# Performance work log

Hardware: AMD Instinct MI355X
Metric: run time of the kernel (lower is better)

Reference implementation:

```python
import jax, jax.numpy as jnp
from jax import lax
import numpy as np

D_MODEL = 1024
BATCH = 8
SEQ = 2048
DEPTH = 1
DEC_BATCH = 128
DEC_SEQ = 1

D_CONV = D_MODEL // 2
CONF_KERNEL = 31
N_HEADS = 8
HEAD_K = 128
HEAD_V = 128
QK_DIM = N_HEADS * HEAD_K
V_DIM = N_HEADS * HEAD_V
QKV_DIM = 2 * QK_DIM + V_DIM
SHORT_CONV = 4
CHUNK = 64
D_FF = 4 * D_MODEL
N_MOD = 6
EPS = 1e-6
IN_SIZES = (2 * D_CONV, QKV_DIM, V_DIM, N_HEADS, N_HEADS, D_MODEL, D_MODEL)
IN_OFFSETS = tuple(int(o) for o in np.cumsum(IN_SIZES)[:-1])
D_IN = int(sum(IN_SIZES))


def rms_norm(x, w):
    xf = x.astype(jnp.float32)
    y = xf * lax.rsqrt(jnp.mean(xf * xf, axis=-1, keepdims=True) + EPS)
    return (y * w.astype(jnp.float32)).astype(x.dtype)


def layer_norm(x, w, b):
    xf = x.astype(jnp.float32)
    mu = jnp.mean(xf, axis=-1, keepdims=True)
    xc = xf - mu
    var = jnp.mean(xc * xc, axis=-1, keepdims=True)
    y = xc * lax.rsqrt(var + EPS) * w.astype(jnp.float32) + b.astype(jnp.float32)
    return y.astype(x.dtype)


def l2norm(x):
    return x * lax.rsqrt(jnp.sum(x * x, axis=-1, keepdims=True) + EPS)


def causal_depthwise_conv(x_ext, w):
    c = x_ext.shape[-1]
    return lax.conv_general_dilated(
        x_ext, w.astype(x_ext.dtype)[:, None, :], window_strides=(1,), padding='VALID',
        dimension_numbers=('NWC', 'WIO', 'NWC'), feature_group_count=c)


def gated_delta_rule(q, k, v, g, beta, s0):
    bsz, seqlen, nh, dk = q.shape
    dv = v.shape[-1]
    f32 = jnp.float32
    q = l2norm(q.astype(f32)) * (dk ** -0.5)
    k = l2norm(k.astype(f32))
    v = v.astype(f32)
    g = g.astype(f32)
    beta = beta.astype(f32)
    csz = min(CHUNK, seqlen)
    pad = (-seqlen) % csz
    if pad:
        padf = lambda t: jnp.pad(t, [(0, 0), (0, pad)] + [(0, 0)] * (t.ndim - 2))
        q, k, v, g, beta = padf(q), padf(k), padf(v), padf(g), padf(beta)
    lp = seqlen + pad
    nc = lp // csz
    to_c = lambda t: t.reshape(bsz, nc, csz, nh, t.shape[-1]).transpose(0, 3, 1, 2, 4)
    q, k, v = to_c(q), to_c(k), to_c(v)
    g = g.reshape(bsz, nc, csz, nh).transpose(0, 3, 1, 2)
    beta = beta.reshape(bsz, nc, csz, nh).transpose(0, 3, 1, 2)
    g = jnp.cumsum(g, axis=-1)
    tri_incl = jnp.tril(jnp.ones((csz, csz), dtype=bool))
    tri_strict = jnp.tril(jnp.ones((csz, csz), dtype=bool), -1)
    decay = jnp.exp(jnp.where(tri_incl, g[..., :, None] - g[..., None, :], -jnp.inf))
    k_beta = k * beta[..., None]
    v_beta = v * beta[..., None]
    lower = jnp.where(tri_strict, jnp.einsum('bhncd,bhnsd->bhncs', k_beta, k) * decay, 0.0)
    eye = jnp.eye(csz, dtype=f32)
    t_inv = lax.linalg.triangular_solve(eye + lower, jnp.broadcast_to(eye, lower.shape),
                                        left_side=True, lower=True, unit_diagonal=True)
    value = jnp.einsum('bhncs,bhnsv->bhncv', t_inv, v_beta)
    k_cumdecay = jnp.einsum('bhncs,bhnsd->bhncd', t_inv, k_beta * jnp.exp(g)[..., None])
    attn_intra = jnp.einsum('bhncd,bhnsd->bhncs', q, k) * decay

    def step(s, inp):
        q_c, k_c, val_c, kcd_c, att_c, g_c = inp
        v_new = val_c - jnp.einsum('bhck,bhkv->bhcv', kcd_c, s)
        o_c = (jnp.einsum('bhck,bhkv->bhcv', q_c * jnp.exp(g_c)[..., None], s)
               + jnp.einsum('bhcs,bhsv->bhcv', att_c, v_new))
        g_last = g_c[..., -1]
        s = (s * jnp.exp(g_last)[..., None, None]
             + jnp.einsum('bhck,bhcv->bhkv', k_c * jnp.exp(g_last[..., None] - g_c)[..., None], v_new))
        return s, o_c

    xs = tuple(jnp.moveaxis(t, 2, 0) for t in (q, k, value, k_cumdecay, attn_intra, g))
    s_fin, o = lax.scan(step, s0.astype(f32), xs)
    o = o.transpose(1, 0, 3, 2, 4).reshape(bsz, lp, nh, dv)[:, :seqlen]
    return o, s_fin


def hybrid_layer(x, c, conf_buf, qkv_buf, s0, w_ada, b_ada, norm1_w, w_in, conf_dw_w, conf_dw_b,
                 conf_ln_w, conf_ln_b, w_conf_out, gdn_conv_w, a_log, dt_bias, gdn_norm_w,
                 w_gdn_out, w_o, norm2_w, w_ff1, w_ff2):
    bsz, seqlen, _ = x.shape
    f32 = jnp.float32
    mod = jnp.einsum('bd,de->be', jax.nn.silu(c), w_ada) + b_ada
    shift1, scale1, gate1, shift2, scale2, gate2 = [m[:, None, :] for m in jnp.split(mod, N_MOD, axis=-1)]
    h = rms_norm(x, norm1_w) * (1 + scale1) + shift1
    proj = jnp.einsum('bld,de->ble', h, w_in)
    u_glu, qkv_raw, z, b_raw, a_raw, gate_a, gate_b = jnp.split(proj, IN_OFFSETS, axis=-1)

    glu = u_glu[..., :D_CONV] * jax.nn.sigmoid(u_glu[..., D_CONV:])
    glu_ext = jnp.concatenate([conf_buf.astype(glu.dtype), glu], axis=1)
    new_conf = glu_ext[:, glu_ext.shape[1] - (CONF_KERNEL - 1):]
    a = causal_depthwise_conv(glu_ext, conf_dw_w) + conf_dw_b
    a = jax.nn.silu(layer_norm(a, conf_ln_w, conf_ln_b))
    y_a = jnp.einsum('blc,cd->bld', a, w_conf_out)

    qkv_ext = jnp.concatenate([qkv_buf.astype(qkv_raw.dtype), qkv_raw], axis=1)
    new_qkv = qkv_ext[:, qkv_ext.shape[1] - (SHORT_CONV - 1):]
    qkv = jax.nn.silu(causal_depthwise_conv(qkv_ext, gdn_conv_w))
    q, k, v = jnp.split(qkv, (QK_DIM, 2 * QK_DIM), axis=-1)
    q = q.reshape(bsz, seqlen, N_HEADS, HEAD_K)
    k = k.reshape(bsz, seqlen, N_HEADS, HEAD_K)
    v = v.reshape(bsz, seqlen, N_HEADS, HEAD_V)
    beta = jax.nn.sigmoid(b_raw.astype(f32))
    g = -jnp.exp(a_log.astype(f32)) * jax.nn.softplus(a_raw.astype(f32) + dt_bias.astype(f32))
    o, s_new = gated_delta_rule(q, k, v, g, beta, s0)
    o = rms_norm(o.astype(x.dtype), gdn_norm_w) * jax.nn.silu(z.reshape(bsz, seqlen, N_HEADS, HEAD_V))
    y_b = jnp.einsum('blhv,hvd->bld', o, w_gdn_out.reshape(N_HEADS, HEAD_V, D_MODEL))

    merged = jax.nn.sigmoid(gate_a) * y_a + jax.nn.sigmoid(gate_b) * y_b
    x = x + gate1 * jnp.einsum('bld,de->ble', merged, w_o)

    h2 = rms_norm(x, norm2_w) * (1 + scale2) + shift2
    f = jnp.square(jax.nn.relu(jnp.einsum('bld,df->blf', h2, w_ff1)))
    x = x + gate2 * jnp.einsum('blf,fd->bld', f, w_ff2)
    return x, new_conf, new_qkv, s_new.astype(x.dtype)


def _normal(k, shape, scale):
    return jax.random.normal(k, shape, jnp.float32) * scale


def setup_inputs(seed: int = 0) -> dict:
    key = jax.random.key(seed)
    ks = jax.random.split(key, 32)
    dt = jnp.exp(jax.random.uniform(ks[20], (DEPTH, N_HEADS), jnp.float32, np.log(1e-3), np.log(1e-1)))
    return {
        'x_prompt': _normal(ks[0], (BATCH, SEQ, D_MODEL), 1.0),
        'x_sample': _normal(ks[1], (DEC_BATCH, DEC_SEQ, D_MODEL), 1.0),
        'c_prompt': _normal(ks[2], (BATCH, D_MODEL), 1.0),
        'c_sample': _normal(ks[3], (DEC_BATCH, D_MODEL), 1.0),
        'state_conf_conv': _normal(ks[4], (DEPTH, DEC_BATCH, CONF_KERNEL - 1, D_CONV), 0.5),
        'state_qkv_conv': _normal(ks[5], (DEPTH, DEC_BATCH, SHORT_CONV - 1, QKV_DIM), 1.0),
        'state_delta': _normal(ks[6], (DEPTH, DEC_BATCH, N_HEADS, HEAD_K, HEAD_V), 0.1),
        'w_ada': _normal(ks[7], (DEPTH, D_MODEL, N_MOD * D_MODEL), D_MODEL ** -0.5),
        'b_ada': _normal(ks[8], (DEPTH, N_MOD * D_MODEL), 0.02),
        'norm1_w': 1.0 + _normal(ks[9], (DEPTH, D_MODEL), 0.02),
        'w_in': _normal(ks[10], (DEPTH, D_MODEL, D_IN), D_MODEL ** -0.5),
        'conf_dw_w': _normal(ks[11], (DEPTH, CONF_KERNEL, D_CONV), CONF_KERNEL ** -0.5),
        'conf_dw_b': _normal(ks[12], (DEPTH, D_CONV), 0.02),
        'conf_ln_w': 1.0 + _normal(ks[13], (DEPTH, D_CONV), 0.02),
        'conf_ln_b': _normal(ks[14], (DEPTH, D_CONV), 0.02),
        'w_conf_out': _normal(ks[15], (DEPTH, D_CONV, D_MODEL), D_CONV ** -0.5),
        'gdn_conv_w': _normal(ks[16], (DEPTH, SHORT_CONV, QKV_DIM), SHORT_CONV ** -0.5),
        'a_log': jnp.log(jax.random.uniform(ks[17], (DEPTH, N_HEADS), jnp.float32, 1.0, 16.0)),
        'dt_bias': dt + jnp.log(-jnp.expm1(-dt)),
        'gdn_norm_w': 1.0 + _normal(ks[18], (DEPTH, HEAD_V), 0.02),
        'w_gdn_out': _normal(ks[19], (DEPTH, V_DIM, D_MODEL), V_DIM ** -0.5),
        'w_o': _normal(ks[21], (DEPTH, D_MODEL, D_MODEL), D_MODEL ** -0.5),
        'norm2_w': 1.0 + _normal(ks[22], (DEPTH, D_MODEL), 0.02),
        'w_ff1': _normal(ks[23], (DEPTH, D_MODEL, D_FF), D_MODEL ** -0.5),
        'w_ff2': _normal(ks[24], (DEPTH, D_FF, D_MODEL), D_FF ** -0.5),
        'final_norm_w': 1.0 + _normal(ks[25], (D_MODEL,), 0.02),
    }


def reference(x_prompt, x_sample, c_prompt, c_sample, state_conf_conv, state_qkv_conv, state_delta,
              w_ada, b_ada, norm1_w, w_in, conf_dw_w, conf_dw_b, conf_ln_w, conf_ln_b, w_conf_out,
              gdn_conv_w, a_log, dt_bias, gdn_norm_w, w_gdn_out, w_o, norm2_w, w_ff1, w_ff2,
              final_norm_w):
    bp = x_prompt.shape[0]
    hp, hs = x_prompt, x_sample
    conf_p, qkv_p, delta_p = [], [], []
    conf_s, qkv_s, delta_s = [], [], []
    for l in range(DEPTH):
        lw = (w_ada[l], b_ada[l], norm1_w[l], w_in[l], conf_dw_w[l], conf_dw_b[l], conf_ln_w[l],
              conf_ln_b[l], w_conf_out[l], gdn_conv_w[l], a_log[l], dt_bias[l], gdn_norm_w[l],
              w_gdn_out[l], w_o[l], norm2_w[l], w_ff1[l], w_ff2[l])
        conf0 = jnp.zeros((bp, CONF_KERNEL - 1, D_CONV), x_prompt.dtype)
        qkv0 = jnp.zeros((bp, SHORT_CONV - 1, QKV_DIM), x_prompt.dtype)
        s00 = jnp.zeros((bp, N_HEADS, HEAD_K, HEAD_V), jnp.float32)
        hp, cp, qp, sp = hybrid_layer(hp, c_prompt, conf0, qkv0, s00, *lw)
        hs, cs, qs, ss = hybrid_layer(hs, c_sample, state_conf_conv[l], state_qkv_conv[l], state_delta[l], *lw)
        conf_p.append(cp); qkv_p.append(qp); delta_p.append(sp)
        conf_s.append(cs); qkv_s.append(qs); delta_s.append(ss)
    y_prompt = rms_norm(hp, final_norm_w)
    y_sample = rms_norm(hs, final_norm_w)
    return (y_prompt, y_sample, jnp.stack(conf_p), jnp.stack(qkv_p), jnp.stack(delta_p),
            jnp.stack(conf_s), jnp.stack(qkv_s), jnp.stack(delta_s))
```

## Files before the change

### kernel.hip

```cpp
#include <hip/hip_runtime.h>
#include <stdint.h>
#include <cstdio>

#define DI __device__ __forceinline__
typedef unsigned short u16;
typedef __bf16 bf2_t __attribute__((ext_vector_type(2)));
typedef float f2_t __attribute__((ext_vector_type(2)));
using bf16x8 = __attribute__((ext_vector_type(8))) short;
using f32x16 = __attribute__((ext_vector_type(16))) float;
using f32x4 = __attribute__((ext_vector_type(4))) float;
using u32x4 = __attribute__((ext_vector_type(4))) unsigned;
#define MFMA(a, b, c) __builtin_amdgcn_mfma_f32_32x32x16_bf16((a), (b), (c), 0, 0, 0)

constexpr int R = 16512, RP = 16384, D = 1024, DC = 512, QKV = 3072, NIN = 4096, DFF = 4096;
constexpr float EPS = 1e-6f;
constexpr int LDF = 4160;
constexpr float QSCALE = 0.08838834764831845f;

constexpr size_t OFF_BAR   = 0;
constexpr size_t OFF_MOD   = 16384;
constexpr size_t OFF_GB    = OFF_MOD + 3342336;
constexpr size_t OFF_EGL   = OFF_GB + 1056768;
constexpr size_t OFF_SSQ   = OFF_EGL + 8192;
constexpr size_t OFF_WIN   = OFF_SSQ + 2113536;
// ... 189 lines not shown
#undef SA
#undef SB
#undef STAGE_A
#undef STAGE_B
#undef LDA
#undef LDB
#undef MMA
}
DI void zero_acc(f32x4 (&acc)[2][2][4][2]) {
#pragma unroll
  for (int a = 0; a < 2; ++a)
#pragma unroll
    for (int b = 0; b < 2; ++b)
#pragma unroll
      for (int m = 0; m < 4; ++m)
#pragma unroll
        for (int n = 0; n < 2; ++n) acc[a][b][m][n] = (f32x4){0.f, 0.f, 0.f, 0.f};
}
template <class F> DI void tile_apply(const f32x4 (&acc)[2][2][4][2], int brow, int bcol, F f) {
  int t_ = threadIdx.x;
  asm volatile("" : "+v"(t_));
  const int wid = t_ >> 6, lane = t_ & 63, wr = wid >> 2, wc = wid & 3, fr = lane & 15, fq = lane >> 4;
#pragma unroll
  for (int ai = 0; ai < 2; ++ai)
#pragma unroll
    for (int m = 0; m < 4; ++m) {
      const int row = brow + ai * 128 + wr * 64 + m * 16 + fr;
#pragma unroll
      for (int bj = 0; bj < 2; ++bj)
#pragma unroll
        for (int n = 0; n < 2; ++n) f(row, bcol + bj * 128 + wc * 32 + n * 16 + 4 * fq, acc[ai][bj][m][n]);
      __builtin_amdgcn_sched_barrier(0);
    }
}
constexpr int TLD = 132;
template <class F> DI void tile_epilogue(const f32x4 (&acc)[2][2][4][2], int brow, int bcol, char* shm, F f) {
  int t_ = threadIdx.x;
  asm volatile("" : "+v"(t_));
  const int wid = t_ >> 6, lane = t_ & 63, wr = wid >> 2, wc = wid & 3, fr = lane & 15, fq = lane >> 4;
  float* T = (float*)shm;
#pragma unroll
  for (int bj = 0; bj < 2; ++bj) {
#pragma unroll
    for (int ai = 0; ai < 2; ++ai)
#pragma unroll
      for (int m = 0; m < 4; ++m)
#pragma unroll
        for (int n = 0; n < 2; ++n)
          *(f32x4*)(T + (ai * 128 + wr * 64 + m * 16 + fr) * TLD + wc * 32 + n * 16 + 4 * fq) = acc[ai][bj][m][n];
    __syncthreads();
    const int cg = (t_ & 31) * 4, r0 = t_ >> 5;
#pragma unroll 4
    for (int i = 0; i < 16; ++i) {
      const int rl = r0 + 16 * i;
      const f32x4 v = *(const f32x4*)(T + rl * TLD + cg);
      f(brow + rl, bcol + bj * 128 + cg, v);
    }
    __syncthreads();
  }
}
template <class F> DI void gemm_pass(const u16* A, int lda, const u16* Bt, int ldb, int N, int K, char* shm, F f) {
  const int nN = N >> 8, nunits = 64 * nN;
  for (int u = blockIdx.x; u < nunits; u += gridDim.x) {
    const int pm = u % 64, pn = u / 64;
    f32x4 acc[2][2][4][2];
    zero_acc(acc);
    gemm256(acc, A, lda, Bt, ldb, pm * 256, pn * 256, K, shm);
    tile_epilogue(acc, pm * 256, pn * 256, shm, f);
  }
}
template <int NTL, class CM, class E> DI void skinny(const u16* __restrict__ A, int lda, int row0, int nrows, const u16* __restrict__ Bt, int ldb, int K, CM cm, E epi) {
  int t_ = threadIdx.x;
  asm volatile("" : "+v"(t_));
  const int wid = t_ >> 6, lane = t_ & 63, fr = lane & 15, fq = lane >> 4;
  for (int mt = wid; mt * 16 < nrows; mt += 8) {
    int rr = mt * 16 + fr; const bool valid = rr < nrows; if (!valid) rr = nrows - 1;
    const u16* ap = A + (size_t)(row0 + rr) * lda + 8 * fq;
#pragma unroll
    for (int ntl = 0; ntl < NTL; ++ntl) {
      const u16* bp = Bt + (size_t)cm(ntl * 16 + fr) * ldb + 8 * fq;
      f32x4 acc = {0.f, 0.f, 0.f, 0.f};
#pragma unroll 16
      for (int ks = 0; ks < (K >> 5); ++ks) {
        const bf16x8 a = *(const bf16x8*)(ap + ks * 32);
        const bf16x8 b = *(const bf16x8*)(bp + ks * 32);
        acc = __builtin_amdgcn_mfma_f32_16x16x32_bf16(b, a, acc, 0, 0, 0);
      }
      if (valid) epi(row0 + rr, ntl, fq, acc, lane);
    }
  }
}
DI int map_in(int n) {
  if (n < 1024) { const int pn = n >> 8, c = n & 255; return c < 128 ? (pn * 128 + c) : (512 + pn * 128 + c - 128); }
  return n;
}
DI void phase_convert(const Params& p, char* smem) {
  float* tile = (float*)smem;
  const int tid = threadIdx.x;
  constexpr int NJ = 10;
  constexpr int pre[NJ + 1] = {0, 1024, 1280, 1536, 1792, 1920, 2176, 2432, 3456, 4480, 6016};
  for (int t = blockIdx.x; t < 6016; t += gridDim.x) {
    int j = 0, base = 0;
#pragma unroll
    for (int q = 1; q < NJ; ++q) if (t >= pre[q]) { j = q; base = pre[q]; }
    const int lt = t - base;
    const float* src; int ld, K; u16* dst; int moff = 0; int ldd = 0;
    switch (j) {
      case 0: src = p.w_in; ld = 7184; K = 1024; dst = (u16*)(p.ws + OFF_WIN); break;
      case 1: src = p.w_in; ld = 7184; K = 1024; dst = (u16*)(p.ws + OFF_WZ); moff = 4096; break;
      case 2: src = p.w_in; ld = 7184; K = 1024; dst = (u16*)(p.ws + OFF_WGA); moff = 5136; break;
      case 3: src = p.w_in; ld = 7184; K = 1024; dst = (u16*)(p.ws + OFF_WGB); moff = 6160; break;
      case 4: src = p.w_conf_out; ld = 1024; K = 512; dst = (u16*)(p.ws + OFF_WCONF); break;
      case 5: src = p.w_gdn_out; ld = 1024; K = 1024; dst = (u16*)(p.ws + OFF_WGDN); break;
      case 6: src = p.w_o; ld = 1024; K = 1024; dst = (u16*)(p.ws + OFF_WO); break;
      case 7: src = p.w_ff1; ld = 4096; K = 1024; dst = (u16*)(p.ws + OFF_W1); break;
      case 8: src = p.w_ff2; ld = 1024; K = 4096; dst = (u16*)(p.ws + OFF_W2); ldd = LDF; break;
      default: src = p.w_ada; ld = 6144; K = 1024; dst = (u16*)(p.ws + OFF_WADA); break;
    }
    const int nkt = K >> 6;
    const int n0 = (lt / nkt) * 64, k0 = (lt % nkt) * 64;
    {
      const int nn = tid & 63, ty = tid >> 6;
      const int sc = (j == 0) ? map_in(n0 + nn) : (n0 + nn + moff);
#pragma unroll
      for (int i = 0; i < 8; ++i) {
        const int kk = ty + 8 * i;
        tile[kk * 65 + nn] = src[(size_t)(k0 + kk) * ld + sc];
      }
    }
    __syncthreads();
    {
      const int nn = tid >> 3, kq = (tid & 7) * 8;
      uint4 o0;
      const float* tp = tile + kq * 65 + nn;
      o0.x = pk2(tp[0 * 65], tp[1 * 65]);  o0.y = pk2(tp[2 * 65], tp[3 * 65]);
      o0.z = pk2(tp[4 * 65], tp[5 * 65]);  o0.w = pk2(tp[6 * 65], tp[7 * 65]);
      *(uint4*)(dst + (size_t)(n0 + nn) * (ldd ? ldd : K) + k0 + kq) = o0;
    }
    __syncthreads();
  }
  u16* Ac = (u16*)(p.ws + OFF_AC);
  for (int e = blockIdx.x * NT + tid; e < 256 * 256; e += gridDim.x * NT) {
    const int row = e >> 8, c4 = (e & 255) * 4;
    float4 v = make_float4(0.f, 0.f, 0.f, 0.f);
    if (row < 8) v = *(const float4*)(p.c_prompt + row * 1024 + c4);
    else if (row < 136) v = *(const float4*)(p.c_sample + (row - 8) * 1024 + c4);
    uint2 o; o.x = pk2(siluf_(v.x), siluf_(v.y)); o.y = pk2(siluf_(v.z), siluf_(v.w));
    *(uint2*)(Ac + row * 1024 + c4) = o;
  }
}

constexpr int WBA_LD = 1028;
template <bool BA> DI void phase_modnorm(const Params& p, const float* xa, const float* xb, const float* nw, int shift_off, int scale_off, u16* dst, char* smem) {
  const int lane = threadIdx.x & 63;
  const int gw = blockIdx.x * 8 + (threadIdx.x >> 6), nw_ = gridDim.x * 8;
  const float* mod = (const float*)(p.ws + OFF_MOD);
  float* wba = (float*)smem;
  if (BA) {
    for (int e = threadIdx.x; e < 16384; e += NT) { const int c = e >> 4, j = e & 15; wba[j * WBA_LD + c] = p.w_in[(size_t)c * 7184 + 5120 + j]; }
    __syncthreads();
  }
  float* gb = (float*)(p.ws + OFF_GB);
  for (int row = gw; row < R; row += nw_) {
    const float* xr = row < RP ? xa + (size_t)row * 1024 : xb + (size_t)(row - RP) * 1024;
    float4 v[4]; float ss = 0.f;
#pragma unroll
    for (int i = 0; i < 4; ++i) { v[i] = *(const float4*)(xr + (lane + 64 * i) * 4); ss += v[i].x * v[i].x + v[i].y * v[i].y + v[i].z * v[i].z + v[i].w * v[i].w; }
    ss = wsum(ss);
    const float rstd = rsqrtf(ss * (1.f / 1024.f) + EPS);
    const float* mr = mod + (size_t)mrow_of(row) * 6144;
    float ba[16];
    if (BA) {
#pragma unroll
      for (int j = 0; j < 16; ++j) ba[j] = 0.f;
    }
#pragma unroll
    for (int i = 0; i < 4; ++i) {
      const int c = (lane + 64 * i) * 4;
      const float4 w = *(const float4*)(nw + c), sc = *(const float4*)(mr + scale_off + c), sh = *(const float4*)(mr + shift_off + c);
      const float h0 = v[i].x * rstd * w.x * (1.f + sc.x) + sh.x, h1 = v[i].y * rstd * w.y * (1.f + sc.y) + sh.y;
      const float h2 = v[i].z * rstd * w.z * (1.f + sc.z) + sh.z, h3 = v[i].w * rstd * w.w * (1.f + sc.w) + sh.w;
      uint2 o; o.x = pk2(h0, h1); o.y = pk2(h2, h3);
      *(uint2*)(dst + (size_t)row * 1024 + c) = o;
      if (BA) {
#pragma unroll
        for (int j = 0; j < 16; ++j) { const float4 ww = *(const float4*)(wba + j * WBA_LD + c); ba[j] += h0 * ww.x + h1 * ww.y + h2 * ww.z + h3 * ww.w; }
        __builtin_amdgcn_sched_barrier(0);
      }
    }
    if (BA) {
#pragma unroll
      for (int w = 8; w >= 1; w >>= 1) {
        const bool up = (lane & w) != 0;
#pragma unroll
        for (int j = 0; j < w; ++j) {
          const float keep = up ? ba[j + w] : ba[j];
          const float send = up ? ba[j] : ba[j + w];
          ba[j] = keep + __shfl_xor(send, w, 64);
        }
      }
      float tot = ba[0];
      tot += __shfl_xor(tot, 16, 64); tot += __shfl_xor(tot, 32, 64);
      if (lane < 8) gb[(size_t)row * 16 + lane] = sigmoidf_(tot);
      else if (lane < 16) gb[(size_t)row * 16 + lane] = -__expf(p.a_log[lane - 8]) * softplusf_(tot + p.dt_bias[lane - 8]);
    }
  }
  if (BA) __syncthreads();
}

constexpr int LKN = 136, LKT = 72;
DI void d1_item(const Params& p, int item, char* smem) {
  int tid = threadIdx.x & 255;
  asm volatile("" : "+v"(tid));
  const int lane = tid & 63, wave = __builtin_amdgcn_readfirstlane(tid >> 6);
  const int r = lane & 31, hh = lane >> 5;
  const int h = item & 7, n = (item >> 3) & 31, b = item >> 8;
  const int rowbase = b * 2048 + n * 64;
  u16* kn  = (u16*)smem;
  u16* qn  = (u16*)(smem + 17408);
  u16* knT = (u16*)(smem + 34816);
  u16* vT  = (u16*)(smem + 53248);
  float* Gs = (float*)(smem + 71680);
  float* Bs = Gs + 64;
  float* Amat = (float*)(smem + 17408);
  u16* Tb = (u16*)smem;
  u16* Tg = (u16*)(smem + 17408);
  u16* qkv = (u16*)(p.ws + OFF_QKV);
  const u16* halo = (const u16*)(p.ws + OFF_HALO);
  const float* gb = (const float*)(p.ws + OFF_GB);

  if (wave == 0) {
    float g = gb[(size_t)(rowbase + lane) * 16 + 8 + h];
    const float be = gb[(size_t)(rowbase + lane) * 16 + h];
#pragma unroll
    for (int m = 1; m < 64; m <<= 1) { float t = __shfl_up(g, m, 64); if (lane >= m) g += t; }
    Gs[lane] = g; Bs[lane] = be;
  }
  {
    const int cp = lane;
#pragma unroll
    for (int X = 0; X < 3; ++X) {
      const int cb = X * 1024 + h * 128 + 2 * cp;
      float w[4][2];
#pragma unroll
      for (int j = 0; j < 4; ++j) { float2 t = *(const float2*)(p.gdn_conv_w + j * 3072 + cb); w[j][0] = t.x; w[j][1] = t.y; }
      float xw[3][2];
#pragma unroll
      for (int j = 0; j < 3; ++j) {
        const int rr = wave * 16 - 3 + j;
        unsigned u = 0u;
        if (rr >= 0) u = *(const unsigned*)(qkv + (size_t)(rowbase + rr) * 3072 + cb);
        else if (n > 0) u = *(const unsigned*)(halo + ((size_t)((b * 32 + n - 1) * 3 + (rr + 3))) * 3072 + cb);
        xw[j][0] = bf_lo(u); xw[j][1] = bf_hi(u);
      }
      float o[16][2];
#pragma unroll
      for (int t = 0; t < 16; ++t) {
        const unsigned u = *(const unsigned*)(qkv + (size_t)(rowbase + wave * 16 + t) * 3072 + cb);
        const float x0 = bf_lo(u), x1 = bf_hi(u);
        const float a0 = w[0][0] * xw[0][0] + w[1][0] * xw[1][0] + w[2][0] * xw[2][0] + w[3][0] * x0;
        const float a1 = w[0][1] * xw[0][1] + w[1][1] * xw[1][1] + w[2][1] * xw[2][1] + w[3][1] * x1;
        o[t][0] = siluf_(a0); o[t][1] = siluf_(a1);
        xw[0][0] = xw[1][0]; xw[0][1] = xw[1][1]; xw[1][0] = xw[2][0]; xw[1][1] = xw[2][1]; xw[2][0] = x0; xw[2][1] = x1;
      }
      if (X < 2) {
#pragma unroll
        for (int t = 0; t < 16; ++t) {
          const float ss = wsum(o[t][0] * o[t][0] + o[t][1] * o[t][1]);
          const float rs = rsqrtf(ss + EPS);
          o[t][0] *= rs; o[t][1] *= rs;
        }
      }
#pragma unroll
      for (int t = 0; t < 16; ++t) {
        const int row = wave * 16 + t;
        const unsigned pk = pk2(o[t][0], o[t][1]);
        if (X == 0) { *(unsigned*)(qn + row * LKN + 2 * cp) = pk; }
        else if (X == 1) {
          *(unsigned*)(kn + row * LKN + 2 * cp) = pk;
          knT[(2 * cp) * LKT + row] = (u16)(pk & 0xffffu); knT[(2 * cp + 1) * LKT + row] = (u16)(pk >> 16);
        } else {
          vT[(2 * cp) * LKT + row] = (u16)(pk & 0xffffu); vT[(2 * cp + 1) * LKT + row] = (u16)(pk >> 16);
        }
      }
    }
  }
  __syncthreads();
  const float Glast = Gs[63];
#pragma unroll
  for (int ff = 0; ff < 4; ++ff) {
    const int f = wave * 4 + ff;
    const int it = f >> 3, kb = (f >> 1) & 3, s = f & 1;
    const int i = it * 32 + r;
    const float sc = QSCALE * __expf(Gs[i]);
    const uint2 a = *(const uint2*)(qn + i * LKN + kb * 32 + 16 * s + 4 * hh);
    const uint2 c = *(const uint2*)(qn + i * LKN + kb * 32 + 16 * s + 4 * hh + 8);
    uint4 o;
    o.x = pk2(bf_lo(a.x) * sc, bf_hi(a.x) * sc); o.y = pk2(bf_lo(a.y) * sc, bf_hi(a.y) * sc);
    o.z = pk2(bf_lo(c.x) * sc, bf_hi(c.x) * sc); o.w = pk2(bf_lo(c.y) * sc, bf_hi(c.y) * sc);
    *(uint4*)((char*)qkv + (size_t)(rowbase + 4 * f + (lane >> 4)) * 6144 + h * 256 + (lane & 15) * 16) = o;
  }
  char* ext = p.ws + OFF_EXTRA + (size_t)item * 24576;
#pragma unroll
  for (int ff = 0; ff < 4; ++ff) {
    const int f = wave * 4 + ff;
    const int kt = f >> 2, pb = (f >> 1) & 1, s = f & 1;
    const int k = kt * 32 + r;
    const int p0 = pb * 32 + 16 * s + 4 * hh;
// ... 471 lines not shown
    qk += kv.x * qv.x + kv.y * qv.y + kv.z * qv.z + kv.w * qv.w;
  }
  part[(kh * 3 + 0) * 128 + v] = kS; part[(kh * 3 + 1) * 128 + v] = qS; part[(kh * 3 + 2) * 128 + v] = qk;
  __syncthreads();
  kS = part[0 * 128 + v] + part[3 * 128 + v];
  qS = part[1 * 128 + v] + part[4 * 128 + v];
  qk = part[2 * 128 + v] + part[5 * 128 + v];
  const float vnew = vs[v] * beta - beta * eg * kS;
  const float o = eg * qS + qk * vnew;
  float* Sd = p.out + OUT_DELTAS + (size_t)(s * 8 + h) * 16384 + (size_t)(kh * 64) * 128 + v;
#pragma unroll
  for (int k4 = 0; k4 < 16; ++k4) {
    const float4 kv = *(const float4*)(ks + kh * 64 + k4 * 4);
    Sd[(4 * k4 + 0) * 128] = Sr[4 * k4 + 0] * eg + kv.x * vnew;
    Sd[(4 * k4 + 1) * 128] = Sr[4 * k4 + 1] * eg + kv.y * vnew;
    Sd[(4 * k4 + 2) * 128] = Sr[4 * k4 + 2] * eg + kv.z * vnew;
    Sd[(4 * k4 + 3) * 128] = Sr[4 * k4 + 3] * eg + kv.w * vnew;
  }
  if (kh == 0) {
    ((u16*)((char*)p.out + (size_t)R * 1024 * 2))[(size_t)row * 1024 + h * 128 + v] = f2bf(o);
    const float so = wsum(o * o);
    if (lane == 0) { float* sq = (float*)(p.ws + OFF_SSQ) + ((size_t)row * 8 + h) * 4; sq[wave] = so; sq[wave + 2] = 0.f; }
  }
  __syncthreads();
}

__global__ void __launch_bounds__(512, 2) fwd_megakernel(Params p) {
  __shared__ __attribute__((aligned(1024))) char smem[SMEM_BYTES];
  const int tid = threadIdx.x, lane = tid & 63, wave = tid >> 6;
  const int fr = lane & 15, fq = lane >> 4;
  uint4* xb_words = (uint4*)(smem + 2 * HALF_SMEM);
  if (tid == 0) *xb_words = make_uint4(0u, 0u, 0u, 0u);
  __syncthreads();
  XcdBarrier xb = xcd_barrier_post((unsigned*)(p.ws + OFF_BAR), (volatile LAS unsigned*)xb_words);
  const int G = gridDim.x, bid = blockIdx.x;
  float* mod = (float*)(p.ws + OFF_MOD);
  u16* hbuf = (u16*)p.out;
  u16* obuf = (u16*)((char*)p.out + (size_t)R * 1024 * 2);
  const float* ssq = (const float*)(p.ws + OFF_SSQ);
  u16* merged = (u16*)(p.ws + OFF_MERGED);
  u16* tmp2 = (u16*)(p.ws + OFF_TMP2);

  PH(0) phase_convert(p, smem);
  xcd_barrier(xb);

  PH(1) for (int sb = bid; sb < 256; sb += G) {
    skinny<2>((const u16*)(p.ws + OFF_AC), 1024, 0, 136, (const u16*)(p.ws + OFF_WADA), 1024, 1024,
      [&](int j) { return sb * 24 + (j < 24 ? j : 23); },
      [&](int row, int ntl, int q, f32x4 v, int ln) {
        const int j = ntl * 16 + 4 * q;
        if (j < 24) {
          const int col = sb * 24 + j;
          const float4 bb = *(const float4*)(p.b_ada + col);
          *(float4*)(mod + (size_t)row * 6144 + col) = make_float4(v[0] + bb.x, v[1] + bb.y, v[2] + bb.z, v[3] + bb.w);
        }
      });
  }
  xcd_barrier(xb);

  PH(2) phase_modnorm<true>(p, p.x_prompt, p.x_sample, p.norm1_w, 0, 1024, hbuf, smem);
  xcd_barrier(xb);

  PH(3) {
    u16* glu = (u16*)(p.ws + OFF_GLU);
    u16* qkv = (u16*)(p.ws + OFF_QKV);
    u16* halo = (u16*)(p.ws + OFF_HALO);
    auto f_glu_st = [&](int row, int ch, f32x4 gl) {
      uint2 o; o.x = pk2(gl[0], gl[1]); o.y = pk2(gl[2], gl[3]);
      *(uint2*)(glu + (size_t)row * 512 + ch) = o;
      if (row < RP) { const int b = row >> 11, tt = row & 2047; if (tt >= 2018) *(float4*)(p.out + OUT_CONFP + (size_t)(b * 30 + tt - 2018) * 512 + ch) = make_float4(gl[0], gl[1], gl[2], gl[3]); }
      else *(float4*)(p.out + OUT_CONFS + (size_t)((row - RP) * 30 + 29) * 512 + ch) = make_float4(gl[0], gl[1], gl[2], gl[3]);
    };
    auto f_glu = [&](int row, int ch, f32x4 a, f32x4 g) {
      f32x4 gl;
#pragma unroll
      for (int j = 0; j < 4; ++j) gl[j] = a[j] * sigmoidf_(g[j]);
      f_glu_st(row, ch, gl);
    };
    auto f_qkv = [&](int row, int col, f32x4 a) {
      const float4 v = make_float4(a[0], a[1], a[2], a[3]);
      uint2 o; o.x = pk2(v.x, v.y); o.y = pk2(v.z, v.w);
      *(uint2*)(qkv + (size_t)row * 3072 + col) = o;
      if (row < RP) {
        const int b = row >> 11, tt = row & 2047;
        if ((tt & 63) >= 61) *(uint2*)(halo + (size_t)((b * 32 + (tt >> 6)) * 3 + (tt & 63) - 61) * 3072 + col) = o;
        if (tt >= 2045) *(float4*)(p.out + OUT_QKVP + (size_t)(b * 3 + tt - 2045) * 3072 + col) = v;
      } else *(float4*)(p.out + OUT_QKVS + (size_t)((row - RP) * 3 + 2) * 3072 + col) = v;
    };
    int u = bid;
    for (; u < 64 * 4; u += G) {
      const int pm = u % 64, pn = u / 64;
      f32x4 acc[2][2][4][2];
      zero_acc(acc);
      gemm256(acc, hbuf, 1024, (const u16*)(p.ws + OFF_WIN), 1024, pm * 256, pn * 256, 1024, smem);
      {
        int t_ = threadIdx.x;
        asm volatile("" : "+v"(t_));
        const int wr = t_ >> 8, wc = (t_ >> 6) & 3, fr_ = t_ & 15, fq_ = (t_ >> 4) & 3;
        float* T = (float*)smem;
#pragma unroll
        for (int ai = 0; ai < 2; ++ai)
#pragma unroll
          for (int m = 0; m < 4; ++m)
#pragma unroll
            for (int n = 0; n < 2; ++n) {
              f32x4 gl;
#pragma unroll
              for (int j = 0; j < 4; ++j) gl[j] = acc[ai][0][m][n][j] * sigmoidf_(acc[ai][1][m][n][j]);
              *(f32x4*)(T + (ai * 128 + wr * 64 + m * 16 + fr_) * TLD + wc * 32 + n * 16 + 4 * fq_) = gl;
            }
        __syncthreads();
        const int cg = (t_ & 31) * 4, r0 = t_ >> 5;
#pragma unroll 4
        for (int i = 0; i < 16; ++i) {
          const int rl = r0 + 16 * i;
          const f32x4 v = *(const f32x4*)(T + rl * TLD + cg);
          f_glu_st(pm * 256 + rl, pn * 128 + cg, v);
        }
        __syncthreads();
      }
    }
    for (; u < 64 * 16; u += G) {
      const int pm = u % 64, pn = u / 64;
      f32x4 acc[2][2][4][2];
      zero_acc(acc);
      gemm256(acc, hbuf, 1024, (const u16*)(p.ws + OFF_WIN), 1024, pm * 256, pn * 256, 1024, smem);
      tile_epilogue(acc, pm * 256, pn * 256 - 1024, smem, f_qkv);
    }
    for (int sb = bid; sb < 256; sb += G) {
      if (sb < 64) {
        skinny<1>(hbuf, 1024, RP, 128, (const u16*)(p.ws + OFF_WIN), 1024, 1024,
          [&](int j) { const int ch = sb * 8 + (j & 7); return (ch >> 7) * 256 + (ch & 127) + ((j >> 3) << 7); },
          [&](int row, int ntl, int q, f32x4 v, int ln) {
            f32x4 g;
#pragma unroll
            for (int j = 0; j < 4; ++j) g[j] = __shfl(v[j], (ln + 32) & 63, 64);
            if (q < 2) f_glu(row, sb * 8 + 4 * q, v, g);
          });
      } else {
        skinny<1>(hbuf, 1024, RP, 128, (const u16*)(p.ws + OFF_WIN), 1024, 1024,
          [&](int j) { return 1024 + (sb - 64) * 16 + j; },
          [&](int row, int ntl, int q, f32x4 v, int ln) { f_qkv(row, (sb - 64) * 16 + 4 * q, v); });
      }
    }
  }
  xcd_barrier(xb);

  PH(4) for (int base = bid * 2; base < 2048; base += 2 * G) d1_item(p, base + (tid >> 8), smem + (tid >> 8) * HALF_SMEM);
  xcd_barrier(xb);

  PH(5) {
    const int half = tid >> 8;
    char* hs = smem + half * HALF_SMEM;
    if (G >= 128) {
      if (bid < 64) d2_block(p, bid, smem);
      else {
        const int hb = (bid - 64) * 2, st = (G - 64) * 2;
        for (int base = hb; base < 512; base += st) conf_prompt_item(p, base + half, hs);
        for (int base = hb; base < 32; base += st) conf_sample_item(p, base + half);
        if (st == 384) {
          delta_sample_item(p, hb + half, hs);
          delta_sample_item(p, 384 + hb + half, hs);
          if (hb >= 128) delta_sample_item(p, 768 + (hb - 128) + half, hs);
        } else {
          for (int base = hb; base < 1024; base += st) delta_sample_item(p, base + half, hs);
        }
      }
    } else {
      for (int u = bid; u < 64; u += G) { d2_block(p, u, smem); __syncthreads(); }
      for (int base = bid * 2; base < 512; base += 2 * G) conf_prompt_item(p, base + half, hs);
      for (int base = bid * 2; base < 32; base += 2 * G) conf_sample_item(p, base + half);
      for (int base = bid * 2; base < 1024; base += 2 * G) delta_sample_item(p, base + half, hs);
    }
  }
  xcd_barrier(xb);

  PH(6) {
    auto f_z = [&](int row, int col, f32x4 a) {
      const float4 sq4 = *(const float4*)(ssq + ((size_t)row * 8 + (col >> 7)) * 4);
      const float rstd = rsqrtf((sq4.x + sq4.y + sq4.z + sq4.w) * (1.f / 128.f) + EPS);
      const float4 gw = *(const float4*)(p.gdn_norm_w + (col & 127));
      u16* op = obuf + (size_t)row * 1024 + col;
      const uint2 u = *(const uint2*)op;
      uint2 o;
      o.x = pk2(bf_lo(u.x) * rstd * gw.x * siluf_(a[0]), bf_hi(u.x) * rstd * gw.y * siluf_(a[1]));
      o.y = pk2(bf_lo(u.y) * rstd * gw.z * siluf_(a[2]), bf_hi(u.y) * rstd * gw.w * siluf_(a[3]));
      *(uint2*)op = o;
    };
    gemm_pass(hbuf, 1024, (const u16*)(p.ws + OFF_WZ), 1024, 1024, 1024, smem, f_z);
    for (int sb = bid; sb < 256; sb += G)
      skinny<1>(hbuf, 1024, RP, 128, (const u16*)(p.ws + OFF_WZ), 1024, 1024, [&](int j) { return sb * 4 + (j & 3); },
                [&](int row, int ntl, int q, f32x4 v, int ln) { if (q == 0) f_z(row, sb * 4, v); });
  }
  xcd_barrier(xb);

  PH(7) {
    auto f_ga = [&](int row, int col, f32x4 a) {
      uint2 o; o.x = pk2(sigmoidf_(a[0]), sigmoidf_(a[1])); o.y = pk2(sigmoidf_(a[2]), sigmoidf_(a[3]));
      *(uint2*)(merged + (size_t)row * 1024 + col) = o;
    };
    auto f_ya = [&](int row, int col, f32x4 a) {
      u16* mp = merged + (size_t)row * 1024 + col;
      const uint2 u = *(const uint2*)mp;
      uint2 o; o.x = pk2(bf_lo(u.x) * a[0], bf_hi(u.x) * a[1]); o.y = pk2(bf_lo(u.y) * a[2], bf_hi(u.y) * a[3]);
      *(uint2*)mp = o;
    };
    auto f_gb = [&](int row, int col, f32x4 a) {
      uint2 o; o.x = pk2(sigmoidf_(a[0]), sigmoidf_(a[1])); o.y = pk2(sigmoidf_(a[2]), sigmoidf_(a[3]));
      *(uint2*)(tmp2 + (size_t)row * 1024 + col) = o;
    };
    auto f_yb = [&](int row, int col, f32x4 a) {
      u16* mp = merged + (size_t)row * 1024 + col;
      const uint2 u = *(const uint2*)mp, s2 = *(const uint2*)(tmp2 + (size_t)row * 1024 + col);
      uint2 o; o.x = pk2(bf_lo(u.x) + bf_lo(s2.x) * a[0], bf_hi(u.x) + bf_hi(s2.x) * a[1]); o.y = pk2(bf_lo(u.y) + bf_lo(s2.y) * a[2], bf_hi(u.y) + bf_hi(s2.y) * a[3]);
      *(uint2*)mp = o;
    };
    auto cm4 = [&](int sb) { return [sb](int j) { return sb * 4 + (j & 3); }; };
    gemm_pass(hbuf, 1024, (const u16*)(p.ws + OFF_WGA), 1024, 1024, 1024, smem, f_ga);
    gemm_pass((const u16*)(p.ws + OFF_AACT), 512, (const u16*)(p.ws + OFF_WCONF), 512, 1024, 512, smem, f_ya);
    gemm_pass(hbuf, 1024, (const u16*)(p.ws + OFF_WGB), 1024, 1024, 1024, smem, f_gb);
    gemm_pass(obuf, 1024, (const u16*)(p.ws + OFF_WGDN), 1024, 1024, 1024, smem, f_yb);
    for (int sb = bid; sb < 256; sb += G) {
      skinny<1>(hbuf, 1024, RP, 128, (const u16*)(p.ws + OFF_WGA), 1024, 1024, cm4(sb), [&](int row, int ntl, int q, f32x4 v, int ln) { if (q == 0) f_ga(row, sb * 4, v); });
      skinny<1>((const u16*)(p.ws + OFF_AACT), 512, RP, 128, (const u16*)(p.ws + OFF_WCONF), 512, 512, cm4(sb), [&](int row, int ntl, int q, f32x4 v, int ln) { if (q == 0) f_ya(row, sb * 4, v); });
      skinny<1>(hbuf, 1024, RP, 128, (const u16*)(p.ws + OFF_WGB), 1024, 1024, cm4(sb), [&](int row, int ntl, int q, f32x4 v, int ln) { if (q == 0) f_gb(row, sb * 4, v); });
      skinny<1>(obuf, 1024, RP, 128, (const u16*)(p.ws + OFF_WGDN), 1024, 1024, cm4(sb), [&](int row, int ntl, int q, f32x4 v, int ln) { if (q == 0) f_yb(row, sb * 4, v); });
    }
  }
  xcd_barrier(xb);

  PH(8) {
    auto f_o = [&](int row, int col, f32x4 a) {
      const float* xr = row < RP ? p.x_prompt + (size_t)row * 1024 : p.x_sample + (size_t)(row - RP) * 1024;
      const float4 xv = *(const float4*)(xr + col), gv = *(const float4*)(mod + (size_t)mrow_of(row) * 6144 + 2048 + col);
      *(float4*)(p.out + (size_t)row * 1024 + col) = make_float4(xv.x + gv.x * a[0], xv.y + gv.y * a[1], xv.z + gv.z * a[2], xv.w + gv.w * a[3]);
    };
    gemm_pass(merged, 1024, (const u16*)(p.ws + OFF_WO), 1024, 1024, 1024, smem, f_o);
    for (int sb = bid; sb < 256; sb += G)
      skinny<1>(merged, 1024, RP, 128, (const u16*)(p.ws + OFF_WO), 1024, 1024, [&](int j) { return sb * 4 + (j & 3); },
                [&](int row, int ntl, int q, f32x4 v, int ln) { if (q == 0) f_o(row, sb * 4, v); });
  }
  xcd_barrier(xb);

  PH(9) phase_modnorm<false>(p, p.out, p.out + (size_t)RP * 1024, p.norm2_w, 3072, 4096, (u16*)(p.ws + OFF_H2), smem);
  xcd_barrier(xb);

  PH(10) {
    u16* f = (u16*)(p.ws + OFF_F);
    auto f_ff1 = [&](int row, int col, f32x4 a) {
      float v[4];
#pragma unroll
      for (int j = 0; j < 4; ++j) { const float t = fmaxf(a[j], 0.f); v[j] = t * t; }
      uint2 o; o.x = pk2(v[0], v[1]); o.y = pk2(v[2], v[3]);
      *(uint2*)(f + (size_t)row * LDF + col) = o;
    };
    gemm_pass((const u16*)(p.ws + OFF_H2), 1024, (const u16*)(p.ws + OFF_W1), 1024, 4096, 1024, smem, f_ff1);
    for (int sb = bid; sb < 256; sb += G)
      skinny<1>((const u16*)(p.ws + OFF_H2), 1024, RP, 128, (const u16*)(p.ws + OFF_W1), 1024, 1024, [&](int j) { return sb * 16 + j; },
                [&](int row, int ntl, int q, f32x4 v, int ln) { f_ff1(row, sb * 16 + 4 * q, v); });
  }
  xcd_barrier(xb);

  PH(11) {
    auto f_ff2 = [&](int row, int col, f32x4 a) {
      float* xp = p.out + (size_t)row * 1024 + col;
      const float4 xv = *(const float4*)xp, gv = *(const float4*)(mod + (size_t)mrow_of(row) * 6144 + 5120 + col);
      *(float4*)xp = make_float4(xv.x + gv.x * a[0], xv.y + gv.y * a[1], xv.z + gv.z * a[2], xv.w + gv.w * a[3]);
    };
    gemm_pass((const u16*)(p.ws + OFF_F), LDF, (const u16*)(p.ws + OFF_W2), LDF, 1024, 4096, smem, f_ff2);
    for (int sb = bid; sb < 256; sb += G)
      skinny<1>((const u16*)(p.ws + OFF_F), LDF, RP, 128, (const u16*)(p.ws + OFF_W2), LDF, 4096, [&](int j) { return sb * 4 + (j & 3); },
                [&](int row, int ntl, int q, f32x4 v, int ln) { if (q == 0) f_ff2(row, sb * 4, v); });
  }
  xcd_barrier(xb);

  PH(12) {
    const int gw = bid * 8 + wave, nw_ = G * 8;
    for (int row = gw; row < R; row += nw_) {
      float* xr = p.out + (size_t)row * 1024;
      float4 v[4]; float ss = 0.f;
#pragma unroll
      for (int i = 0; i < 4; ++i) { v[i] = *(const float4*)(xr + (lane + 64 * i) * 4); ss += v[i].x * v[i].x + v[i].y * v[i].y + v[i].z * v[i].z + v[i].w * v[i].w; }
      ss = wsum(ss);
      const float rstd = rsqrtf(ss * (1.f / 1024.f) + EPS);
#pragma unroll
      for (int i = 0; i < 4; ++i) {
        const int c = (lane + 64 * i) * 4;
        const float4 w = *(const float4*)(p.final_norm_w + c);
        *(float4*)(xr + c) = make_float4(v[i].x * rstd * w.x, v[i].y * rstd * w.y, v[i].z * rstd * w.z, v[i].w * rstd * w.w);
      }
    }
  }
}

extern "C" void kernel_launch(void* const* d_in, const int* in_sizes, int n_in, void* d_out, int out_size, void* d_ws, size_t ws_size,
                              hipStream_t stream) {
  static int grid_blocks = 0;
  if (!grid_blocks) {
    int dev = 0, cus = 0, per_cu = 0;
    hipGetDevice(&dev);
    hipDeviceGetAttribute(&cus, hipDeviceAttributeMultiprocessorCount, dev);
    hipOccupancyMaxActiveBlocksPerMultiprocessor(&per_cu, (const void*)fwd_megakernel, NT, 0);
    if (per_cu > 1) per_cu = 1;
    if (per_cu < 1) per_cu = 1;
    grid_blocks = cus * per_cu;
  }
  Params p{};
  const float** pp = (const float**)&p;
  for (int i = 0; i < 26; ++i) pp[i] = (const float*)d_in[i];
  p.out = (float*)d_out; p.ws = (char*)d_ws;
  if (ws_size < WS_NEED) { fprintf(stderr, "workspace too small: %zu < %zu\n", ws_size, (size_t)WS_NEED); return; }
  hipMemsetAsync(d_ws, 0, XCD_BAR_WORDS * 4, stream);
  void* args[] = {&p};
  hipError_t e = hipLaunchCooperativeKernel((const void*)fwd_megakernel, dim3(grid_blocks), dim3(NT), args, 0, stream);
  if (e != hipSuccess) fprintf(stderr, "cooperative launch failed: %s (grid %d)\n", hipGetErrorString(e), grid_blocks);
}
```

Baseline: 1.216 ms.

## Replace static phase-5 work split with atomic dynamic work queue

Phase 5 used to reserve the first 64 blocks for d2_block and split the conv/delta items statically over the remaining blocks. Now every block first runs its share of d2_block, then pulls conv-prompt, conv-sample and delta-sample work pairs from a global atomic counter. The goal is to balance uneven item costs across blocks. It also adds asm barriers on threadIdx in two phases to steer register allocation. Risks are atomic contention, two extra __syncthreads per dequeue, and the need for the queue counter to be zeroed before launch.

```diff
diff --git a/kernel.hip b/kernel.hip
--- a/kernel.hip
+++ b/kernel.hip
@@ -365,8 +365,10 @@
 
 constexpr int WBA_LD = 1028;
 template <bool BA> DI void phase_modnorm(const Params& p, const float* xa, const float* xb, const float* nw, int shift_off, int scale_off, u16* dst, char* smem) {
-  const int lane = threadIdx.x & 63;
-  const int gw = blockIdx.x * 8 + (threadIdx.x >> 6), nw_ = gridDim.x * 8;
+  int tmn = threadIdx.x;
+  asm volatile("" : "+v"(tmn));
+  const int lane = tmn & 63;
+  const int gw = blockIdx.x * 8 + (tmn >> 6), nw_ = gridDim.x * 8;
   const float* mod = (const float*)(p.ws + OFF_MOD);
   float* wba = (float*)smem;
   if (BA) {
@@ -1144,26 +1146,20 @@
   PH(5) {
     const int half = tid >> 8;
     char* hs = smem + half * HALF_SMEM;
-    if (G >= 128) {
-      if (bid < 64) d2_block(p, bid, smem);
-      else {
-        const int hb = (bid - 64) * 2, st = (G - 64) * 2;
-        for (int base = hb; base < 512; base += st) conf_prompt_item(p, base + half, hs);
-        for (int base = hb; base < 32; base += st) conf_sample_item(p, base + half);
-        if (st == 384) {
-          delta_sample_item(p, hb + half, hs);
-          delta_sample_item(p, 384 + hb + half, hs);
-          if (hb >= 128) delta_sample_item(p, 768 + (hb - 128) + half, hs);
-        } else {
-          for (int base = hb; base < 1024; base += st) delta_sample_item(p, base + half, hs);
-        }
-      }
-    } else {
-      for (int u = bid; u < 64; u += G) { d2_block(p, u, smem); __syncthreads(); }
-      for (int base = bid * 2; base < 512; base += 2 * G) conf_prompt_item(p, base + half, hs);
-      for (int base = bid * 2; base < 32; base += 2 * G) conf_sample_item(p, base + half);
-      for (int base = bid * 2; base < 1024; base += 2 * G) delta_sample_item(p, base + half, hs);
-    }
+    for (int u = bid; u < 64; u += G) { d2_block(p, u, smem); __syncthreads(); }
+    unsigned* qhead = (unsigned*)(p.ws + OFF_BAR) + 64;
+    volatile unsigned* qslot = (volatile unsigned*)(smem + 2 * HALF_SMEM + 32);
+    auto deq = [&]() -> int {
+      if (tid == 0) *qslot = __hip_atomic_fetch_add(qhead, 1u, __ATOMIC_RELAXED, __HIP_MEMORY_SCOPE_AGENT);
+      __syncthreads();
+      const int v = __builtin_amdgcn_readfirstlane((int)*qslot);
+      __syncthreads();
+      return v;
+    };
+    int idx = deq();
+    for (; idx < 256; idx = deq()) conf_prompt_item(p, 2 * idx + half, hs);
+    for (; idx < 272; idx = deq()) conf_sample_item(p, 2 * (idx - 256) + half);
+    for (; idx < 784; idx = deq()) delta_sample_item(p, 2 * (idx - 272) + half, hs);
   }
   xcd_barrier(xb);
 
@@ -1267,6 +1263,9 @@
   xcd_barrier(xb);
 
   PH(12) {
+    int t12 = threadIdx.x;
+    asm volatile("" : "+v"(t12));
+    const int lane = t12 & 63, wave = t12 >> 6;
     const int gw = bid * 8 + wave, nw_ = G * 8;
     for (int row = gw; row < R; row += nw_) {
       float* xr = p.out + (size_t)row * 1024;
```

Measured after the change: 1.208 ms. Within noise of the previous version (-0.7%).
